# Kernel optimization log

Measured on AMD Instinct MI355X. Metric: run time of the kernel, lower is better.

The kernel has to match this reference:

```python
import math
import jax, jax.numpy as jnp
from jax import lax

D_MODEL = 1024
BATCH = 4
SEQ = 4096
DEPTH = 2
DEC_BATCH = 8
DEC_SEQ = 4096

N_META = 16
N_MIXERS = 2
N_GDN_LAYERS = (DEPTH + 1) // 2
N_MLA_LAYERS = DEPTH // 2
NORM_EPS = 1e-6

GDN_HEADS = 8
GDN_DK = 128
GDN_DV = 256
GDN_CONV = 5
GDN_CHUNK = 64
GDN_QK_WIDTH = GDN_HEADS * GDN_DK
GDN_V_WIDTH = GDN_HEADS * GDN_DV
GDN_CONV_CH = 2 * GDN_QK_WIDTH + GDN_V_WIDTH
GDN_IN = GDN_CONV_CH + GDN_V_WIDTH + 4 * GDN_HEADS

MLA_HEADS = 16
MLA_Q_LORA = 512
MLA_KV_LORA = 256
MLA_NOPE = 128
MLA_ROPE = 64
MLA_DQK = MLA_NOPE + MLA_ROPE
MLA_DV = 128
MLA_V_WIDTH = MLA_HEADS * MLA_DV
MLA_IN = MLA_Q_LORA + MLA_KV_LORA + MLA_ROPE + MLA_V_WIDTH
ROPE_THETA = 10000.0
Q_BLOCK = 128


def _rmsnorm(x, g):
    xf = x.astype(jnp.float32)
    y = xf * lax.rsqrt(jnp.mean(xf * xf, axis=-1, keepdims=True) + NORM_EPS)
    return (y * g.astype(jnp.float32)).astype(x.dtype)


def _l2norm(x):
    xf = x.astype(jnp.float32)
    return xf * lax.rsqrt(jnp.sum(xf * xf, axis=-1, keepdims=True) + NORM_EPS)


def _gated_delta_chunked(q, k, v, beta, g):
    B, T, H, DK = q.shape
    DV = v.shape[-1]
    C = GDN_CHUNK
    N = T // C

    def blk(t):
        t = jnp.moveaxis(t, 2, 1)
        return t.reshape((B, H, N, C) + t.shape[3:])

    q, k, v, beta, g = blk(q), blk(k), blk(v), blk(beta), blk(g)
    gc = jnp.cumsum(g, axis=-1)
    gl = gc[..., -1]
    diff = gc[..., :, None] - gc[..., None, :]
    idx = jnp.arange(C)
    strict = idx[:, None] > idx[None, :]
    incl = idx[:, None] >= idx[None, :]
    decay_strict = jnp.exp(jnp.where(strict, diff, -jnp.inf))
    decay_incl = jnp.exp(jnp.where(incl, diff, -jnp.inf))
    kb = k * beta[..., None]
    a = jnp.einsum('bhnid,bhnjd->bhnij', kb, k) * decay_strict + jnp.eye(C, dtype=q.dtype)
    rhs = jnp.concatenate([v * beta[..., None], kb * jnp.exp(gc)[..., None]], axis=-1)
    sol = lax.linalg.triangular_solve(a, rhs, left_side=True, lower=True, unit_diagonal=True)
    u, w = sol[..., :DV], sol[..., DV:]
    attn = jnp.einsum('bhnid,bhnjd->bhnij', q, k) * decay_incl
    qg = q * jnp.exp(gc)[..., None]
    kd = k * jnp.exp(gl[..., None] - gc)[..., None]

    def step(S, inp):
        qg_c, w_c, u_c, kd_c, attn_c, gl_c = inp
        v_new = u_c - jnp.einsum('bhcd,bhde->bhce', w_c, S)
        o = jnp.einsum('bhcd,bhde->bhce', qg_c, S) + jnp.einsum('bhij,bhje->bhie', attn_c, v_new)
        S = S * jnp.exp(gl_c)[..., None, None] + jnp.einsum('bhcd,bhce->bhde', kd_c, v_new)
        return S, o

    xs = (jnp.moveaxis(qg, 2, 0), jnp.moveaxis(w, 2, 0), jnp.moveaxis(u, 2, 0),
          jnp.moveaxis(kd, 2, 0), jnp.moveaxis(attn, 2, 0), jnp.moveaxis(gl, 2, 0))
    S0 = jnp.zeros((B, H, DK, DV), q.dtype)
    _, o = lax.scan(step, S0, xs)
    o = jnp.moveaxis(o, 0, 2).reshape(B, H, T, DV)
    return jnp.moveaxis(o, 1, 2)


def _pad_seq(t, front, back):
    return jnp.pad(t, ((0, 0), (front, back)) + ((0, 0),) * (t.ndim - 2))


def _bidir_gated_delta(q, k, v, beta, g):
    L = q.shape[1]
    P = (-N_META) % GDN_CHUNK
    fwd = _gated_delta_chunked(_pad_seq(q, P, 0), _pad_seq(k, P, 0), _pad_seq(v, P, 0),
                               _pad_seq(beta[:, :, 0], P, 0), _pad_seq(g[:, :, 0], P, 0))[:, P:]
    qr, kr, vr = jnp.flip(q, 1), jnp.flip(k, 1), jnp.flip(v, 1)
    br, grv = jnp.flip(beta[:, :, 1], 1), jnp.flip(g[:, :, 1], 1)
    bwd = _gated_delta_chunked(_pad_seq(qr, 0, P), _pad_seq(kr, 0, P), _pad_seq(vr, 0, P),
                               _pad_seq(br, 0, P), _pad_seq(grv, 0, P))[:, :L]
    return fwd + jnp.flip(bwd, 1)


def _gdn_mixer(h, w_in, conv_w, a_log, dt_bias, o_norm_g, w_out):
    B, L, _ = h.shape
    proj = h @ w_in
    qkv = proj[..., :GDN_CONV_CH]
    z = proj[..., GDN_CONV_CH:GDN_CONV_CH + GDN_V_WIDTH]
    ba = proj[..., GDN_CONV_CH + GDN_V_WIDTH:].reshape(B, L, 2, 2, GDN_HEADS)
    half = GDN_CONV // 2
    qkv_p = jnp.pad(qkv, ((0, 0), (half, half), (0, 0)))
    conv = qkv_p[:, 0:L] * conv_w[0]
    for j in range(1, GDN_CONV):
        conv = conv + qkv_p[:, j:j + L] * conv_w[j]
    qkv = jax.nn.silu(conv)
    q = _l2norm(qkv[..., :GDN_QK_WIDTH].reshape(B, L, GDN_HEADS, GDN_DK)) * (GDN_DK ** -0.5)
    k = _l2norm(qkv[..., GDN_QK_WIDTH:2 * GDN_QK_WIDTH].reshape(B, L, GDN_HEADS, GDN_DK))
    v = qkv[..., 2 * GDN_QK_WIDTH:].reshape(B, L, GDN_HEADS, GDN_DV).astype(jnp.float32)
    beta = jax.nn.sigmoid(ba[:, :, 0].astype(jnp.float32))
    g = -jnp.exp(a_log.astype(jnp.float32)) * jax.nn.softplus(
        ba[:, :, 1].astype(jnp.float32) + dt_bias.astype(jnp.float32))
    o = _bidir_gated_delta(q, k, v, beta, g)
    o = _rmsnorm(o, o_norm_g).astype(h.dtype)
    y = o.reshape(B, L, GDN_V_WIDTH) * jax.nn.silu(z)
    return y @ w_out


def _rope(x, cos, sin):
    r = x.shape[-1] // 2
    x1, x2 = x[..., :r], x[..., r:]
    return jnp.concatenate([x1 * cos - x2 * sin, x2 * cos + x1 * sin], axis=-1).astype(x.dtype)


def _block_attention(q, k, v):
    B, L, H, Dq = q.shape
    nb = -(-L // Q_BLOCK)
    qp = _pad_seq(q, 0, nb * Q_BLOCK - L)
    qb = jnp.moveaxis(qp.reshape(B, nb, Q_BLOCK, H, Dq), 1, 0)
    scale = Dq ** -0.5

    def one(qblk):
        s = jnp.einsum('bqhd,bkhd->bhqk', qblk, k, preferred_element_type=jnp.float32) * scale
        p = jax.nn.softmax(s, axis=-1)
        return jnp.einsum('bhqk,bkhd->bqhd', p.astype(v.dtype), v)

    o = lax.map(one, qb)
    return jnp.moveaxis(o, 0, 1).reshape(B, nb * Q_BLOCK, H, v.shape[-1])[:, :L]


def _mla_mixer(h, w_in, q_norm_g, kv_norm_g, w_uq, w_ukv, qk_q_g, qk_k_g, w_out):
    B, L, _ = h.shape
    proj = h @ w_in
    o1 = MLA_Q_LORA
    o2 = o1 + MLA_KV_LORA
    o3 = o2 + MLA_ROPE
    cq = _rmsnorm(proj[..., :o1], q_norm_g)
    ckv = _rmsnorm(proj[..., o1:o2], kv_norm_g)
    k_pe = proj[..., o2:o3]
    z = proj[..., o3:]
    q = (cq @ w_uq).reshape(B, L, MLA_HEADS, MLA_DQK)
    kv = (ckv @ w_ukv).reshape(B, L, MLA_HEADS, MLA_NOPE + MLA_DV)
    k_nope, v = kv[..., :MLA_NOPE], kv[..., MLA_NOPE:]
    k = jnp.concatenate([k_nope, jnp.broadcast_to(k_pe[:, :, None, :], (B, L, MLA_HEADS, MLA_ROPE))], axis=-1)
    q = _rmsnorm(q, qk_q_g)
    k = _rmsnorm(k, qk_k_g)
    pos = jnp.arange(L, dtype=jnp.float32)
    inv = ROPE_THETA ** (-jnp.arange(0, MLA_ROPE, 2, dtype=jnp.float32) / MLA_ROPE)
    ang = pos[:, None] * inv[None, :]
    cos = jnp.cos(ang)[:, None, :]
    sin = jnp.sin(ang)[:, None, :]
    q = jnp.concatenate([q[..., :MLA_NOPE], _rope(q[..., MLA_NOPE:], cos, sin)], axis=-1)
    k = jnp.concatenate([k[..., :MLA_NOPE], _rope(k[..., MLA_NOPE:], cos, sin)], axis=-1)
    o = _block_attention(q, k, v)
    y = o.reshape(B, L, MLA_V_WIDTH) * jax.nn.silu(z)
    return y @ w_out


def _trunk(x, meta_tokens, ln_g, gdn_w_in, gdn_conv_w, gdn_a_log, gdn_dt_bias, gdn_o_norm_g, gdn_w_out,
           mla_w_in, mla_q_norm_g, mla_kv_norm_g, mla_w_uq, mla_w_ukv, mla_qk_q_g, mla_qk_k_g, mla_w_out):
    B = x.shape[0]
    meta = jnp.broadcast_to(meta_tokens[None].astype(x.dtype), (B, N_META, D_MODEL))
    h = jnp.concatenate([meta, x], axis=1)
    for i in range(DEPTH):
        hn = _rmsnorm(h, ln_g[i])
        j = i // N_MIXERS
        if i % N_MIXERS == 0:
            out = _gdn_mixer(hn, gdn_w_in[j], gdn_conv_w[j], gdn_a_log[j], gdn_dt_bias[j],
                             gdn_o_norm_g[j], gdn_w_out[j])
        else:
            out = _mla_mixer(hn, mla_w_in[j], mla_q_norm_g[j], mla_kv_norm_g[j], mla_w_uq[j],
                             mla_w_ukv[j], mla_qk_q_g[j], mla_qk_k_g[j], mla_w_out[j])
        h = h + out
    return h[:, N_META:]


def setup_inputs(seed: int = 0) -> dict:
    key = jax.random.key(seed)
    ks = jax.random.split(key, 20)
    f32 = jnp.float32

    def nrm(k, shape, scale):
        return jax.random.normal(k, shape, f32) * scale

    def gain(k, shape):
        return 1.0 + 0.02 * jax.random.normal(k, shape, f32)

    dt = jnp.exp(jax.random.uniform(ks[6], (N_GDN_LAYERS, 2, GDN_HEADS), f32,
                                    math.log(0.001), math.log(0.1)))
    dt_bias = dt + jnp.log(-jnp.expm1(-dt))
    a_log = jnp.log(jax.random.uniform(ks[5], (N_GDN_LAYERS, 2, GDN_HEADS), f32, 1.0, 16.0))
    return {
        'x_prompt': nrm(ks[0], (BATCH, SEQ, D_MODEL), 1.0),
        'x_sample': nrm(ks[1], (DEC_BATCH, DEC_SEQ, D_MODEL), 1.0),
        'meta_tokens': nrm(ks[2], (N_META, D_MODEL), 1.0),
        'ln_g': gain(ks[3], (DEPTH, D_MODEL)),
# ... rest of the reference not shown
```

## Files before the change

### kernel.hip

```cpp
#include <hip/hip_runtime.h>
#include <hip/hip_cooperative_groups.h>
#include <cstdio>
#include <cstdint>
namespace cg = cooperative_groups;

typedef unsigned short u16;
typedef __bf16 bf2_t __attribute__((ext_vector_type(2)));
typedef float f2_t __attribute__((ext_vector_type(2)));
using bf16x8 = __attribute__((ext_vector_type(8))) short;
using s16x4  = __attribute__((ext_vector_type(4))) short;
using f32x16 = __attribute__((ext_vector_type(16))) float;
using f32x4  = __attribute__((ext_vector_type(4))) float;
using u32x4  = __attribute__((ext_vector_type(4))) unsigned;
using u32x2  = __attribute__((ext_vector_type(2))) unsigned;
#define DI __device__ __forceinline__
#define SBAR() __builtin_amdgcn_sched_barrier(0)

DI unsigned pk2(float a, float b) { f2_t v = {a, b}; bf2_t r = __builtin_convertvector(v, bf2_t); return __builtin_bit_cast(unsigned, r); }
DI u16 f2bf(float a) { return (u16)(pk2(a, 0.f) & 0xffffu); }
DI float bf2f(u16 v) { return __uint_as_float(((unsigned)v) << 16); }
DI float bflo(unsigned v) { return __uint_as_float(v << 16); }
DI float bfhi(unsigned v) { return __uint_as_float(v & 0xffff0000u); }
DI int otid() { int t = __builtin_amdgcn_workitem_id_x(); asm volatile("" : "+v"(t)); return t; }
DI int crow(int r, int hi) { return (r & 3) + 8 * (r >> 2) + 4 * hi; }
// ... 258 lines not shown
#pragma unroll
    for (int r = 0; r < 16; ++r) {
#pragma unroll
      for (int m = 16; m >= 1; m >>= 1) ss[r] += __shfl_xor(ss[r], m, 64);
    }
    float gc[6];
#pragma unroll
    for (int b = 0; b < 6; ++b) gc[b] = gq[b * 32 + r32];
#pragma unroll
    for (int r = 0; r < 16; ++r) {
      const int row = m0 + crow(r, hi); const int seq = row / TP, rr = row % TP; int pos = rr - PADR; pos = pos < 0 ? 0 : pos;
      const float rs = rsqrtf(ss[r] * (1.f / 192.f) + EPS);
      const float c = rope[pos * 64 + r32], s = rope[pos * 64 + 32 + r32];
      float x[6];
#pragma unroll
      for (int b = 0; b < 6; ++b) x[b] = acc[0][b][r] * rs * gc[b];
      const float x1 = x[4] * c - x[5] * s, x2 = x[5] * c + x[4] * s; x[4] = x1; x[5] = x2;
      u16* dst = Q + ((long)(seq * 16 + head) * TP + rr) * 192;
#pragma unroll
      for (int b = 0; b < 6; ++b) dst[b * 32 + r32] = f2bf(x[b]);
    }
  } };

struct EpiKV { const float *rowst, *gk, *kper; u16 *Kd, *Vd;
  DI void operator()(f32x16 (&acc)[1][4], int m0, int n0, int lane) const {
    const int r32 = lane & 31, hi = lane >> 5, head = n0 >> 8, isv = (n0 >> 7) & 1;
    if (isv) {
#pragma unroll
      for (int r = 0; r < 16; ++r) {
        const int row = m0 + crow(r, hi); const int seq = row / TP, rr = row % TP; const float rk = rowst[row * 4 + 1];
        u16* vd = Vd + ((long)(seq * 16 + head) * TP + rr) * 128;
#pragma unroll
        for (int b = 0; b < 4; ++b) vd[b * 32 + r32] = f2bf(acc[0][b][r] * rk);
      }
      return;
    }
    float ss[16];
#pragma unroll
    for (int r = 0; r < 16; ++r) {
      const int row = m0 + crow(r, hi); const float rk = rowst[row * 4 + 1]; float s = 0.f;
#pragma unroll
      for (int b = 0; b < 4; ++b) { acc[0][b][r] *= rk; s += acc[0][b][r] * acc[0][b][r]; }
      ss[r] = s;
    }
#pragma unroll
    for (int r = 0; r < 16; ++r) {
#pragma unroll
      for (int m = 16; m >= 1; m >>= 1) ss[r] += __shfl_xor(ss[r], m, 64);
    }
    float gc[4];
#pragma unroll
    for (int b = 0; b < 4; ++b) gc[b] = gk[b * 32 + r32];
#pragma unroll
    for (int r = 0; r < 16; ++r) {
      const int row = m0 + crow(r, hi); const int seq = row / TP, rr = row % TP;
      const float rs = rsqrtf((ss[r] + rowst[row * 4 + 2]) * (1.f / 192.f) + EPS);
      u16* kd = Kd + ((long)(seq * 16 + head) * TP + rr) * 192;
#pragma unroll
      for (int b = 0; b < 4; ++b) kd[b * 32 + r32] = f2bf(acc[0][b][r] * rs * gc[b]);
      kd[128 + r32] = f2bf(kper[(long)row * 64 + r32] * rs);
      kd[160 + r32] = f2bf(kper[(long)row * 64 + 32 + r32] * rs);
    }
  } };

struct EpiMout { float* out; int g;
  DI void operator()(f32x16 (&acc)[2][2], int m0, int n0, int lane) const {
    const int r32 = lane & 31, hi = lane >> 5;
#pragma unroll
    for (int a = 0; a < 2; ++a)
#pragma unroll
      for (int r = 0; r < 16; ++r) {
        const int row = m0 + a * 32 + crow(r, hi);
        const int seq = row / TP, rr = row % TP, pos = rr - PADR, sg = g * GS + seq;
        if (pos < 16) continue;
        float* dst = out + ((long)sg * SEQ + pos - 16) * D;
#pragma unroll
        for (int b = 0; b < 2; ++b) { const int col = n0 + b * 32 + r32; dst[col] += acc[a][b][r]; }
      }
  } };

template <int WM, int WN, int MT, int NT, class Epi>
DI void gemm_phase(const u16* A, int lda, const u16* Bt, int ldb, int K, int Npad, char* lds, const Epi& epi) {
  constexpr int BM = WM * MT * 32, BN = WN * NT * 32;
  const int nM = GR / BM, nN = Npad / BN;
  for (int t = blockIdx.x; t < nM * nN; t += gridDim.x) {
    const int tm = t % nM, tn = t / nM;
    gemm_tile<WM, WN, MT, NT, Epi>(A, lda, Bt, ldb, K, tm * BM, tn * BN, lds, epi);
  }
}

DI void phase_chunk(const Params& p, char* lds) {
  u16* P = (u16*)(p.ws + OFF_P); const u16* HALO = (const u16*)(p.ws + OFF_HALO);
  const float* BA = (const float*)(p.ws + OFF_BA); float* SCg = (float*)(p.ws + OFF_SC);
  u16* TQg = (u16*)(p.ws + OFF_TQ); u16* KTg = (u16*)(p.ws + OFF_KT);
  char* Qs = lds; char* Ks = lds + 16384; float* M0 = (float*)(lds + 32768);
  float* sbeta = (float*)(lds + 98304); float* sg = sbeta + 128; float* sgc = sg + 128;
  const int tid0 = otid();
  for (int item = blockIdx.x; item < GS * 8 * NCHUNK; item += gridDim.x) {
    int tid = tid0; asm volatile("" : "+v"(tid));
    const int lane = tid & 63, wid = tid >> 6, cp = tid & 255, rh = tid >> 8, part = (tid >> 6) & 3;
    const int ch = cp * 2;
    const int chunk = item % NCHUNK, h = (item / NCHUNK) % 8, seq = item / (NCHUNK * 8);
    const int col = ch < 128 ? h * 128 + ch : (ch < 256 ? 1024 + h * 128 + (ch - 128) : 2048 + h * 256 + (ch - 256));
    const int R0 = seq * TP + chunk * 64, cg_ = seq * NCHUNK + chunk;
    unsigned outv[32];
    {
      float w0[5], w1[5];
#pragma unroll
      for (int j = 0; j < 5; ++j) { w0[j] = p.g_conv[j * 4096 + col]; w1[j] = p.g_conv[j * 4096 + col + 1]; }
      unsigned x[36];
#pragma unroll
      for (int i = 0; i < 36; ++i) {
        const int rr = rh * 32 + i - 2;
        unsigned v = 0u;
        if (rr >= 0 && rr < 64) v = *(const unsigned*)(P + (long)(R0 + rr) * 4096 + col);
        else if (rr < 0) { if (cg_ > 0) v = *(const unsigned*)(HALO + ((long)(cg_ - 1) * 4 + 2 + (rr + 2)) * 4096 + col); }
        else { if (cg_ + 1 < GS * NCHUNK) v = *(const unsigned*)(HALO + ((long)(cg_ + 1) * 4 + (rr - 64)) * 4096 + col); }
        x[i] = v;
      }
#pragma unroll
      for (int o = 0; o < 32; ++o) {
        float a0 = 0.f, a1 = 0.f;
#pragma unroll
        for (int j = 0; j < 5; ++j) { a0 += w0[j] * bflo(x[o + j]); a1 += w1[j] * bfhi(x[o + j]); }
        a0 = silu(a0); a1 = silu(a1);
        if (part < 2) {
          float ss = wave_sum(a0 * a0 + a1 * a1);
          float sc = rsqrtf(ss + EPS) * (part == 0 ? 0.08838834764831845f : 1.f);
          a0 *= sc; a1 *= sc;
        }
        const int row = rh * 32 + o;
        if (chunk == 0 && row < PADR) { a0 = 0.f; a1 = 0.f; }
        outv[o] = pk2(a0, a1);
        if ((o & 3) == 3) SBAR();
      }
    }
    __syncthreads();
#pragma unroll
    for (int o = 0; o < 32; ++o) *(unsigned*)(P + (long)(R0 + rh * 32 + o) * 4096 + col) = outv[o];
    if (part < 2) {
      char* dstT = part == 0 ? Qs : Ks; const int chl = ch - part * 128;
#pragma unroll
      for (int o = 0; o < 32; ++o) { const int row = rh * 32 + o;
        *(unsigned*)(dstT + row * 256 + ((((chl >> 3) ^ (row & 7))) << 4) + (chl & 7) * 2) = outv[o]; }
      if (part == 1) {
        u16* kt = KTg + ((long)(seq * 8 + h) * NCHUNK + chunk) * 8192 + (long)chl * 64 + rh * 32;
#pragma unroll
        for (int q4 = 0; q4 < 4; ++q4) {
          u32x4 lo, hi4;
#pragma unroll
          for (int e = 0; e < 4; ++e) { const unsigned a = outv[q4 * 8 + 2 * e], b = outv[q4 * 8 + 2 * e + 1];
            lo[e] = (a & 0xffffu) | (b << 16); hi4[e] = (a >> 16) | (b & 0xffff0000u); }
          *(u32x4*)(kt + q4 * 8) = lo; *(u32x4*)(kt + 64 + q4 * 8) = hi4;
          SBAR();
        }
      }
    }
    if (tid < 128) {
      const int r = tid & 63, dir = tid >> 6; const long row = R0 + r;
      const float b = BA[row * 32 + dir * 8 + h], a = BA[row * 32 + 16 + dir * 8 + h];
      float beta = 1.f / (1.f + __expf(-b));
      float xx = a + p.g_dtb[dir * 8 + h];
      float sp = xx > 20.f ? xx : __logf(1.f + __expf(xx));
      float gg = -__expf(p.g_alog[dir * 8 + h]) * sp;
      if (chunk == 0 && r < PADR) { beta = 0.f; gg = 0.f; }
      float gc = gg;
#pragma unroll
      for (int off = 1; off < 64; off <<= 1) {
        const float up = __shfl_up(gc, off, 64), dn = __shfl_down(gc, off, 64);
        if (dir == 0) { if (r >= off) gc += up; } else { if (r + off < 64) gc += dn; }
      }
      const float gl = __shfl(gc, dir == 0 ? 63 : 0, 64);
      sbeta[dir * 64 + r] = beta; sgc[dir * 64 + r] = gc;
      f32x4 st = {beta, __expf(gc), __expf(gl - gc), __expf(gl)};
      *(f32x4*)(SCg + ((long)((seq * 8 + h) * 2 + dir) * TP + chunk * 64 + r) * 4) = st;
    }
    __syncthreads();
    {
      const int kind = wid >> 2, qi = (wid >> 1) & 1, qj = wid & 1;
      int r32 = lane & 31, hi = lane >> 5;
      asm volatile("" : "+v"(r32), "+v"(hi));
      const char* At = kind ? Qs : Ks;
      f32x16 acc;
#pragma unroll
      for (int r = 0; r < 16; ++r) acc[r] = 0.f;
#pragma unroll
      for (int ks = 0; ks < 8; ++ks) {
        const int c = ks * 2 + hi; const int ra = qi * 32 + r32, rb = qj * 32 + r32;
        bf16x8 af = *(const bf16x8*)(At + ra * 256 + ((c ^ (ra & 7)) << 4));
        bf16x8 bfr = *(const bf16x8*)(Ks + rb * 256 + ((c ^ (rb & 7)) << 4));
        acc = __builtin_amdgcn_mfma_f32_32x32x16_bf16(af, bfr, acc, 0, 0, 0);
        if (ks & 1) SBAR();
      }
      const int j = qj * 32 + r32;
      u16* Ag0 = TQg + ((long)((seq * 8 + h) * 2 + 0) * NCHUNK + chunk) * 8192 + 4096;
      u16* Ag1 = TQg + ((long)((seq * 8 + h) * 2 + 1) * NCHUNK + chunk) * 8192 + 4096;
      const float gj0 = sgc[j], gj1 = sgc[64 + j];
#pragma unroll
      for (int r = 0; r < 16; ++r) {
        const int i = qi * 32 + crow(r, hi);
        const float e0 = __expf(fminf(sgc[i] - gj0, 0.f)), e1 = __expf(fminf(sgc[64 + i] - gj1, 0.f));
        if (kind == 0) {
          M0[i * 64 + j] = j < i ? sbeta[i] * acc[r] * e0 : 0.f;
          M0[4096 + (63 - i) * 64 + (63 - j)] = j > i ? sbeta[64 + i] * acc[r] * e1 : 0.f;
        } else {
          Ag0[i * 64 + j] = f2bf(j <= i ? acc[r] * e0 : 0.f);
          Ag1[i * 64 + j] = f2bf(j >= i ? acc[r] * e1 : 0.f);
        }
        SBAR();
      }
    }
    __syncthreads();
    if (wid < 2) {
      const int d = wid; const float* M = M0 + d * 4096; float* Tl = M0 + 8192 + d * 4096;
#pragma unroll 4
      for (int a = 0; a < 64; ++a) Tl[a * 64 + lane] = 0.f;
#pragma unroll 1
      for (int a = 0; a < 64; ++a) {
        float acc = (a == lane) ? 1.f : 0.f;
        const int nb4 = (a + 3) >> 2;
#pragma unroll 2
        for (int b4 = 0; b4 < nb4; ++b4) {
          const f32x4 m = *(const f32x4*)(M + a * 64 + b4 * 4);
          acc -= m[0] * Tl[(b4 * 4 + 0) * 64 + lane]; acc -= m[1] * Tl[(b4 * 4 + 1) * 64 + lane];
          acc -= m[2] * Tl[(b4 * 4 + 2) * 64 + lane]; acc -= m[3] * Tl[(b4 * 4 + 3) * 64 + lane];
        }
        Tl[a * 64 + lane] = acc;
      }
      u16* Tg = TQg + ((long)((seq * 8 + h) * 2 + d) * NCHUNK + chunk) * 8192;
#pragma unroll 4
      for (int a = 0; a < 64; ++a) {
        const float tv = Tl[a * 64 + lane];
        if (d == 0) Tg[a * 64 + lane] = f2bf(tv); else Tg[(63 - a) * 64 + (63 - lane)] = f2bf(tv);
      }
    }
  }
}

DI bf16x8 pack8(f32x4 a, f32x4 b) { u32x4 w = {pk2(a[0], a[1]), pk2(a[2], a[3]), pk2(b[0], b[1]), pk2(b[2], b[3])}; return __builtin_bit_cast(bf16x8, w); }
DI bf16x8 ld_frag(const char* ptr) { u32x2 lo = *(const u32x2*)ptr; u32x2 hi = *(const u32x2*)(ptr + 32); u32x4 w = {lo[0], lo[1], hi[0], hi[1]}; return __builtin_bit_cast(bf16x8, w); }
#define MFMA16(a, b, c) __builtin_amdgcn_mfma_f32_16x16x32_bf16((a), (b), (c), 0, 0, 0)
constexpr int SB_Q = 0, SB_K = 17408, SB_KT = 34816, SB_T = 53248, SB_A = 62464, SB_V = 71680, SB_SC = 79872, SB_SIZE = 80896;

DI void scan_load(const Params& p, int seq, int h, int dir, int dvq, int cc, char* B, int lt) {
  const u16* P = (const u16*)(p.ws + OFF_P);
  const long R0 = (long)seq * TP + cc * 64;
  const u16* Pq = P + R0 * 4096 + h * 128; const u16* Pk = Pq + 1024; const u16* Pv = P + R0 * 4096 + 2048 + h * 256 + dvq * 64;
  const u16* KTg = (const u16*)(p.ws + OFF_KT) + ((long)(seq * 8 + h) * NCHUNK + cc) * 8192;
  const u16* Tg = (const u16*)(p.ws + OFF_TQ) + ((long)((seq * 8 + h) * 2 + dir) * NCHUNK + cc) * 8192;
  const float* SCg = (const float*)(p.ws + OFF_SC) + ((long)((seq * 8 + h) * 2 + dir) * TP + cc * 64) * 4;
  u32x4 rq[4], rk[4], rkt[4], rt[2], ra[2], rv[2]; f32x4 rs = {0.f, 0.f, 0.f, 0.f};
#pragma unroll
  for (int i = 0; i < 4; ++i) { const int e = lt + 256 * i, row = e >> 4, c = e & 15;
    rq[i] = *(const u32x4*)(Pq + (long)row * 4096 + c * 8); rk[i] = *(const u32x4*)(Pk + (long)row * 4096 + c * 8); }
#pragma unroll
  for (int i = 0; i < 4; ++i) { const int e = lt + 256 * i, row = e >> 3, c = e & 7; rkt[i] = *(const u32x4*)(KTg + row * 64 + c * 8); }
#pragma unroll
  for (int i = 0; i < 2; ++i) { const int e = lt + 256 * i, row = e >> 3, c = e & 7;
    rt[i] = *(const u32x4*)(Tg + row * 64 + c * 8); ra[i] = *(const u32x4*)(Tg + 4096 + row * 64 + c * 8);
    rv[i] = *(const u32x4*)(Pv + (long)row * 4096 + c * 8); }
  if (lt < 64) rs = *(const f32x4*)(SCg + lt * 4);
#pragma unroll
  for (int i = 0; i < 4; ++i) { const int e = lt + 256 * i, row = e >> 4, c = e & 15;
    *(u32x4*)(B + SB_Q + row * 272 + c * 16) = rq[i]; *(u32x4*)(B + SB_K + row * 272 + c * 16) = rk[i]; }
#pragma unroll
  for (int i = 0; i < 4; ++i) { const int e = lt + 256 * i, row = e >> 3, c = e & 7; *(u32x4*)(B + SB_KT + row * 144 + c * 16) = rkt[i]; }
#pragma unroll
  for (int i = 0; i < 2; ++i) { const int e = lt + 256 * i, row = e >> 3, c = e & 7;
    *(u32x4*)(B + SB_T + row * 144 + c * 16) = rt[i]; *(u32x4*)(B + SB_A + row * 144 + c * 16) = ra[i];
    *(u32x4*)(B + SB_V + row * 128 + c * 16) = rv[i]; }
  if (lt < 64) *(f32x4*)(B + SB_SC + lt * 16) = rs;
}

DI void phase_scan(const Params& p, char* lds) {
  for (int item = blockIdx.x; item < GS * 8 * 2 * 4; item += gridDim.x) {
    const int tid = otid(), wid = tid >> 6, lane = tid & 63, n = lane & 15, quad = lane >> 4;
    const int dvq = item & 3, dir = (item >> 2) & 1, h = (item >> 3) & 7, seq = item >> 6;
    u16* O = (u16*)(p.ws + (dir ? OFF_OB : OFF_OF));
    f32x4 S[8];
#pragma unroll
    for (int t = 0; t < 8; ++t) S[t] = (f32x4){0.f, 0.f, 0.f, 0.f};
    __syncthreads();
    if (wid >= 4) scan_load(p, seq, h, dir, dvq, dir ? NCHUNK - 1 : 0, lds, tid - 256);
    __syncthreads();
#pragma unroll 1
    for (int c = 0; c < NCHUNK; ++c) {
      const int cc = dir ? NCHUNK - 1 - c : c;
      if (wid >= 4) {
        if (c + 1 < NCHUNK) scan_load(p, seq, h, dir, dvq, dir ? NCHUNK - 2 - c : c + 1, lds + ((c + 1) & 1) * SB_SIZE, tid - 256);
      } else {
        const char* B = lds + (c & 1) * SB_SIZE;
        const long R0 = (long)seq * TP + cc * 64;
        bf16x8 Sb[4];
#pragma unroll
        for (int ks = 0; ks < 4; ++ks) Sb[ks] = pack8(S[2 * ks], S[2 * ks + 1]);
        f32x4 KS[4], QS[4];
#pragma unroll
        for (int mt = 0; mt < 4; ++mt) {
          KS[mt] = (f32x4){0.f, 0.f, 0.f, 0.f}; QS[mt] = (f32x4){0.f, 0.f, 0.f, 0.f};
#pragma unroll
          for (int ks = 0; ks < 4; ++ks) {
            const int off = (16 * mt + n) * 272 + 64 * ks + 8 * quad;
            KS[mt] = MFMA16(ld_frag(B + SB_K + off), Sb[ks], KS[mt]);
            QS[mt] = MFMA16(ld_frag(B + SB_Q + off), Sb[ks], QS[mt]);
          }
        }
        f32x4 rhs[4], egc[4], ekd[4]; float egl = 1.f;
#pragma unroll
        for (int mt = 0; mt < 4; ++mt)
#pragma unroll
          for (int i = 0; i < 4; ++i) {
            const int row = 16 * mt + 4 * quad + i;
            const f32x4 sc = *(const f32x4*)(B + SB_SC + row * 16);
            const float v = bf2f(*(const u16*)(B + SB_V + row * 128 + (wid * 16 + n) * 2));
            egc[mt][i] = sc[1]; ekd[mt][i] = sc[2]; egl = sc[3];
            rhs[mt][i] = sc[0] * (v - sc[1] * KS[mt][i]);
          }
        bf16x8 Rb[2];
#pragma unroll
        for (int k2 = 0; k2 < 2; ++k2) Rb[k2] = pack8(rhs[2 * k2], rhs[2 * k2 + 1]);
        f32x4 VN[4];
#pragma unroll
        for (int mt = 0; mt < 4; ++mt) {
          VN[mt] = (f32x4){0.f, 0.f, 0.f, 0.f};
#pragma unroll
          for (int k2 = 0; k2 < 2; ++k2) VN[mt] = MFMA16(ld_frag(B + SB_T + (16 * mt + n) * 144 + 64 * k2 + 8 * quad), Rb[k2], VN[mt]);
        }
        bf16x8 Vb[2], Vd[2];
#pragma unroll
        for (int k2 = 0; k2 < 2; ++k2) {
          Vb[k2] = pack8(VN[2 * k2], VN[2 * k2 + 1]);
          Vd[k2] = pack8(VN[2 * k2] * ekd[2 * k2], VN[2 * k2 + 1] * ekd[2 * k2 + 1]);
        }
#pragma unroll
        for (int mt = 0; mt < 4; ++mt) {
          f32x4 o = QS[mt] * egc[mt];
#pragma unroll
          for (int k2 = 0; k2 < 2; ++k2) o = MFMA16(ld_frag(B + SB_A + (16 * mt + n) * 144 + 64 * k2 + 8 * quad), Vb[k2], o);
#pragma unroll
          for (int i = 0; i < 4; ++i) O[(R0 + 16 * mt + 4 * quad + i) * 2048 + h * 256 + dvq * 64 + wid * 16 + n] = f2bf(o[i]);
        }
#pragma unroll
        for (int t = 0; t < 8; ++t) {
          S[t] = S[t] * egl;
#pragma unroll
          for (int k2 = 0; k2 < 2; ++k2) S[t] = MFMA16(ld_frag(B + SB_KT + (16 * t + n) * 144 + 64 * k2 + 8 * quad), Vd[k2], S[t]);
        }
      }
      __syncthreads();
    }
  }
}

DI void phase_gate(const Params& p) {
  u16* OFp = (u16*)(p.ws + OFF_OF); const u16* OBp = (const u16*)(p.ws + OFF_OB); const u16* Z = (const u16*)(p.ws + OFF_Z);
  const int lane = otid() & 63, wv = otid() >> 6;
  for (int it = blockIdx.x * 8 + wv; it < GR * 8; it += gridDim.x * 8) {
    const long off = (long)it * 256 + lane * 4;
    u32x2 a = *(const u32x2*)(OFp + off), b = *(const u32x2*)(OBp + off), z = *(const u32x2*)(Z + off);
    float o0 = bflo(a[0]) + bflo(b[0]), o1 = bfhi(a[0]) + bfhi(b[0]), o2 = bflo(a[1]) + bflo(b[1]), o3 = bfhi(a[1]) + bfhi(b[1]);
    float ss = wave_sum(o0 * o0 + o1 * o1 + o2 * o2 + o3 * o3);
    float rs = rsqrtf(ss * (1.f / 256.f) + EPS);
    u32x2 w = {pk2(o0 * rs * silu(bflo(z[0])), o1 * rs * silu(bfhi(z[0]))), pk2(o2 * rs * silu(bflo(z[1])), o3 * rs * silu(bfhi(z[1])))};
    *(u32x2*)(OFp + off) = w;
  }
}

DI void phase_rowstats(const Params& p) {
  const u16* CQ = (const u16*)(p.ws + OFF_CQ); const u16* CKV = (const u16*)(p.ws + OFF_CKV); const float* KPE = (const float*)(p.ws + OFF_KPE);
  float* rowst = (float*)(p.ws + OFF_ROWST); float* kper = (float*)(p.ws + OFF_KPER); const float* rope = (const float*)(p.ws + OFF_ROPE);
  const int lane = otid() & 63, wv = otid() >> 6;
  for (int row = blockIdx.x * 8 + wv; row < GR; row += gridDim.x * 8) {
    u32x4 q = *(const u32x4*)(CQ + (long)row * 512 + lane * 8);
    float sq = 0.f;
#pragma unroll
    for (int j = 0; j < 4; ++j) { float a = bflo(q[j]), b = bfhi(q[j]); sq += a * a + b * b; }
    u32x2 kv = *(const u32x2*)(CKV + (long)row * 256 + lane * 4);
    float sk = 0.f;
#pragma unroll
    for (int j = 0; j < 2; ++j) { float a = bflo(kv[j]), b = bfhi(kv[j]); sk += a * a + b * b; }
    const float kp = KPE[(long)row * 64 + lane];
    sq = wave_sum(sq); sk = wave_sum(sk); const float sp = wave_sum(kp * kp);
    const float val = kp * p.m_kg[128 + lane];
    const float oth = __shfl_xor(val, 32, 64);
    int pos = row % TP - PADR; pos = pos < 0 ? 0 : pos;
    const int i = lane & 31; const float c = rope[pos * 64 + i], s = rope[pos * 64 + 32 + i];
    kper[(long)row * 64 + lane] = lane < 32 ? val * c - oth * s : val * c + oth * s;
    if (lane == 0) { f32x4 st = {rsqrtf(sq * (1.f / 512.f) + EPS), rsqrtf(sk * (1.f / 256.f) + EPS), sp, 0.f}; *(f32x4*)(rowst + (long)row * 4) = st; }
  }
}

constexpr float ATT_SCALE = 0.07216878364870322f;
constexpr float ATT_THR = 8.f;
constexpr int SHM_V = 64 * 128 * 2, SHM_K = 64 * 192 * 2;
DI int v_st(int k, int c) { const int kk = (k & ~0xC) | ((k & 4) << 1) | ((k & 8) >> 1); return ((kk >> 3) * 4 + (c >> 5)) * 512 + ((kk & 7) * 32 + (c & 31)) * 2; }
DI int v_rd_base(int lane) { return ((lane & 3) << 3) | (((lane >> 2) & 3) << 6) | (((lane >> 4) & 1) << 5) | (((lane >> 5) & 1) << 8); }
constexpr int v_rd_off(int d0, int ks, int half) { return d0 * 512 + ks * 4096 + half * 2048; }
template <int OFF> DI s16x4 tr_read(int vb) {
  s16x4 r; asm volatile("ds_read_b64_tr_b16 %0, %1 offset:%2" : "=&v"(r) : "v"(vb), "i"(OFF) : "memory"); return r;
}
template <int D0> DI void pv_one(f32x16& od, int vb, bf16x8 pa0, bf16x8 pa1, bf16x8 pa2, bf16x8 pa3) {
  const s16x4 l0 = tr_read<v_rd_off(D0, 0, 0)>(vb), h0 = tr_read<v_rd_off(D0, 0, 1)>(vb), l1 = tr_read<v_rd_off(D0, 1, 0)>(vb), h1 = tr_read<v_rd_off(D0, 1, 1)>(vb);
  const s16x4 l2 = tr_read<v_rd_off(D0, 2, 0)>(vb), h2 = tr_read<v_rd_off(D0, 2, 1)>(vb), l3 = tr_read<v_rd_off(D0, 3, 0)>(vb), h3 = tr_read<v_rd_off(D0, 3, 1)>(vb);
  asm volatile("s_waitcnt lgkmcnt(0)" ::: "memory"); SBAR();
#define PKV(L, H) (bf16x8){L[0], L[1], L[2], L[3], H[0], H[1], H[2], H[3]}
  od = __builtin_amdgcn_mfma_f32_32x32x16_bf16(pa0, PKV(l0, h0), od, 0, 0, 0);
  od = __builtin_amdgcn_mfma_f32_32x32x16_bf16(pa1, PKV(l1, h1), od, 0, 0, 0);
  od = __builtin_amdgcn_mfma_f32_32x32x16_bf16(pa2, PKV(l2, h2), od, 0, 0, 0);
  od = __builtin_amdgcn_mfma_f32_32x32x16_bf16(pa3, PKV(l3, h3), od, 0, 0, 0);
#undef PKV
}

DI void attn_item(const u16* __restrict__ Qb, const u16* __restrict__ Kh, const u16* __restrict__ Vh, int q0,
                  u16* __restrict__ Yb, const u16* __restrict__ Zb, char* lds) {
  const int tid = otid(), wid = tid >> 6, lane = tid & 63, r32 = lane & 31, hi = lane >> 5;
  char* V_lds = lds; char* K_lds = lds + 2 * SHM_V;
  float* wsf = (float*)(lds + 2 * SHM_V + 2 * SHM_K) + wid * 64; float* li_l = wsf; float* al_l = wsf + 32;
  constexpr float C = ATT_SCALE * 1.4426950408889634f;
  float m_reg = -1e30f, l_reg = 0.f;
  f32x16 o[4];
#pragma unroll
  for (int d = 0; d < 4; ++d)
#pragma unroll
    for (int r = 0; r < 16; ++r) o[d][r] = 0.f;
  bf16x8 qr[12];
  const int qrow = q0 + wid * 32 + r32;
#pragma unroll
  for (int d0 = 0; d0 < 12; ++d0) {
    bf16x8 z = {0, 0, 0, 0, 0, 0, 0, 0};
    qr[d0] = qrow < TP ? *(const bf16x8*)(Qb + (long)qrow * 192 + d0 * 16 + hi * 8) : z;
  }
  const int sr = tid >> 4, sc = (tid & 15) * 8, vst0 = v_st(sr, sc), vst1 = v_st(32 + sr, sc);
  const int vb0 = (int)(uintptr_t)V_lds + v_rd_base(lane);
  u32x4 kst[3], vst[2];
#define KLOAD(k0) do { _Pragma("unroll") for (int i = 0; i < 3; ++i) { int q = tid + 512 * i; int row = q / 24, c = q % 24; \
      kst[i] = *(const u32x4*)(Kh + (long)((k0) + row) * 192 + c * 8); } } while (0)
#define VLOAD(k0) do { vst[0] = *(const u32x4*)(Vh + (long)((k0) + sr) * 128 + sc); vst[1] = *(const u32x4*)(Vh + (long)((k0) + 32 + sr) * 128 + sc); } while (0)
#define KWRITE(b) do { _Pragma("unroll") for (int i = 0; i < 3; ++i) { int q = tid + 512 * i; int row = q / 24, c = q % 24; \
      *(u32x4*)(K_lds + (b) * SHM_K + row * 384 + ((c * 16) ^ ((row & 7) << 4))) = kst[i]; } } while (0)
#define VWRITE(b) do { *(u32x4*)(V_lds + (b) * SHM_V + vst0) = vst[0]; *(u32x4*)(V_lds + (b) * SHM_V + vst1) = vst[1]; } while (0)
  constexpr int NT = TP / 64;
  __syncthreads();
  KLOAD(0); VLOAD(0); KWRITE(0); VWRITE(0); VLOAD(64);
  __syncthreads();
#pragma unroll 1
  for (int j = 0; j < NT; ++j) {
    const int cur = j & 1;
    f32x16 p0, p1;
#pragma unroll
    for (int r = 0; r < 16; ++r) { p0[r] = 0.f; p1[r] = 0.f; }
    const char* Kc = K_lds + cur * SHM_K;
#pragma unroll
    for (int d0 = 0; d0 < 12; ++d0) {
      const int cb = (d0 * 16 + hi * 8) * 2;
      bf16x8 b0 = *(const bf16x8*)(Kc + r32 * 384 + (cb ^ ((r32 & 7) << 4)));
      bf16x8 b1 = *(const bf16x8*)(Kc + (32 + r32) * 384 + (cb ^ ((r32 & 7) << 4)));
      p0 = __builtin_amdgcn_mfma_f32_32x32x16_bf16(b0, qr[d0], p0, 0, 0, 0);
      p1 = __builtin_amdgcn_mfma_f32_32x32x16_bf16(b1, qr[d0], p1, 0, 0, 0);
      if ((d0 & 1) == 1) SBAR();
    }
    if (j + 1 < NT) { VWRITE(cur ^ 1); KLOAD((j + 1) * 64); }
    if (j == 0) {
#pragma unroll
      for (int r = 0; r < 16; ++r) p0[r] = -1e30f;
#pragma unroll
      for (int r = 0; r < 8; ++r) p1[r] = -1e30f;
    }
    float pmax = p0[0];
#pragma unroll
    for (int r = 1; r < 16; ++r) pmax = fmaxf(pmax, p0[r]);
#pragma unroll
    for (int r = 0; r < 16; ++r) pmax = fmaxf(pmax, p1[r]);
    { auto rr = __builtin_amdgcn_permlane32_swap(__float_as_uint(pmax), __float_as_uint(pmax), false, false);
      pmax = fmaxf(__uint_as_float(rr[0]), __uint_as_float(rr[1])); }
    float mn, alpha;
    if (__all(pmax - m_reg <= ATT_THR / ATT_SCALE)) { mn = m_reg; alpha = 1.f; }
    else { mn = fmaxf(m_reg, pmax); alpha = __builtin_amdgcn_exp2f((m_reg - mn) * C); m_reg = mn; }
    if (__any(alpha < 1.f)) {
      if (hi == 0) al_l[r32] = alpha;
      asm volatile("s_waitcnt lgkmcnt(0)" ::: "memory");
#pragma unroll
      for (int r = 0; r < 16; ++r) { const float a = al_l[crow(r, hi)];
#pragma unroll
        for (int d = 0; d < 4; ++d) o[d][r] *= a; }
    }
    const float mnC = -mn * C;
    float ps = 0.f;
#pragma unroll
    for (int r = 0; r < 16; ++r) { p0[r] = __builtin_amdgcn_exp2f(fmaf(p0[r], C, mnC)); p1[r] = __builtin_amdgcn_exp2f(fmaf(p1[r], C, mnC)); ps += p0[r] + p1[r]; }
    { auto rr = __builtin_amdgcn_permlane32_swap(__float_as_uint(ps), __float_as_uint(ps), false, false);
      ps = __uint_as_float(rr[0]) + __uint_as_float(rr[1]); }
    l_reg = l_reg * alpha + ps;
    bf16x8 pa0, pa1, pa2, pa3;
#define PK4(PP, BASE, OUT) do { unsigned a0 = pk2(PP[BASE + 0], PP[BASE + 1]), a1 = pk2(PP[BASE + 2], PP[BASE + 3]); \
    unsigned b0 = pk2(PP[BASE + 4], PP[BASE + 5]), b1 = pk2(PP[BASE + 6], PP[BASE + 7]); \
    auto r0 = __builtin_amdgcn_permlane32_swap(a0, b0, false, false); auto r1 = __builtin_amdgcn_permlane32_swap(a1, b1, false, false); \
    u32x4 w = {r0[0], r1[0], r0[1], r1[1]}; OUT = __builtin_bit_cast(bf16x8, w); } while (0)
    PK4(p0, 0, pa0); PK4(p0, 8, pa1); PK4(p1, 0, pa2); PK4(p1, 8, pa3);
#undef PK4
    const int vb = vb0 + cur * SHM_V;
    pv_one<0>(o[0], vb, pa0, pa1, pa2, pa3); pv_one<1>(o[1], vb, pa0, pa1, pa2, pa3);
    pv_one<2>(o[2], vb, pa0, pa1, pa2, pa3); pv_one<3>(o[3], vb, pa0, pa1, pa2, pa3);
    if (j + 1 < NT) { KWRITE(cur ^ 1); if (j + 2 < NT) VLOAD((j + 2) * 64); }
    __syncthreads();
  }
#undef KLOAD
#undef VLOAD
#undef KWRITE
#undef VWRITE
  if (hi == 0) li_l[r32] = l_reg;
  asm volatile("s_waitcnt lgkmcnt(0)" ::: "memory");
#pragma unroll
  for (int r = 0; r < 16; ++r) {
    const int orow = q0 + wid * 32 + crow(r, hi);
    const float rl = 1.f / li_l[crow(r, hi)];
    if (orow < TP) {
#pragma unroll
      for (int d0 = 0; d0 < 4; ++d0) {
        const long off = (long)orow * 2048 + d0 * 32 + r32;
        Yb[off] = f2bf(o[d0][r] * rl * silu(bf2f(Zb[off])));
      }
    }
  }
}

DI void phase_attn(const Params& p, char* lds) {
  const u16* QM = (const u16*)(p.ws + OFF_QM); const u16* KM = (const u16*)(p.ws + OFF_KM); const u16* VM = (const u16*)(p.ws + OFF_VM);
  u16* Y = (u16*)(p.ws + OFF_Y); const u16* Z = (const u16*)(p.ws + OFF_Z);
  const int b = blockIdx.x, x = b & 7, lb = b >> 3;
  if (gridDim.x == 256) {
    for (int it = 0; it < 5; ++it) {
      int pair, qb;
      if (it < 4) { pair = x + 8 * (2 * it + (lb >> 4)); qb = lb & 15; }
      else { if (b >= 64) break; pair = b; qb = 16; }
      const int seq = pair >> 4, head = pair & 15;
      attn_item(QM + (long)pair * TP * 192, KM + (long)pair * TP * 192, VM + (long)pair * TP * 128, qb * 256,
                Y + (long)seq * TP * 2048 + head * 128, Z + (long)seq * TP * 2048 + head * 128, lds);
    }
  } else {
    for (int item = b; item < 64 * 17; item += gridDim.x) {
      const int pair = item / 17, qb = item % 17; const int seq = pair >> 4, head = pair & 15;
      attn_item(QM + (long)pair * TP * 192, KM + (long)pair * TP * 192, VM + (long)pair * TP * 128, qb * 256,
                Y + (long)seq * TP * 2048 + head * 128, Z + (long)seq * TP * 2048 + head * 128, lds);
    }
  }
}


#define XB_TMO      128
#define XB_XCNT(j)  (256  + 64 * (j))
#define XB_XSUB(j)  (1280 + 64 * (j))
#define XB_XGEN(j)  (2304 + 64 * (j))
#define XB_TOP      3328
#define XB_TOPGEN   3392
#define XCD_BAR_WORDS 3456
#define XB_SPIN_CAP (1u << 18)
#define LAS __attribute__((address_space(3)))
DI unsigned xb_ld(unsigned* p)              { return __hip_atomic_load(p, __ATOMIC_RELAXED, __HIP_MEMORY_SCOPE_AGENT); }
DI unsigned xb_add(unsigned* p, unsigned v) { return __hip_atomic_fetch_add(p, v, __ATOMIC_RELAXED, __HIP_MEMORY_SCOPE_AGENT); }
DI unsigned xb_xcc_id() { return (unsigned)__builtin_amdgcn_s_getreg((3 << 11) | 20) & 0xFu; }
#define XB_SPIN(cond, bar) do { unsigned _sp = 0; while (cond) { __builtin_amdgcn_s_sleep(1); \
    if ((++_sp & 255u) == 0u) { if (xb_ld(&(bar)[XB_TMO])) break; if (_sp > XB_SPIN_CAP) { atomicAdd(&(bar)[XB_TMO], 1u); break; } } } } while (0)
struct XcdBarrier { unsigned* bar; unsigned x; volatile LAS unsigned* st; };
DI XcdBarrier xcd_barrier_post(unsigned* bar, volatile LAS unsigned* st) {
  XcdBarrier b; b.bar = bar; b.x = xb_xcc_id(); b.st = st;
  if (__builtin_amdgcn_workitem_id_x() == 0) (void)xb_add(&bar[XB_XCNT(b.x)], 1u);
  return b;
}
DI void xcd_barrier_complete(unsigned* bar, unsigned x, unsigned& nloc, unsigned& nx) {
  const unsigned G = gridDim.x * gridDim.y * gridDim.z;
  unsigned sum, cnt, mine, sp = 0u;
  for (;;) {
    sum = 0u; cnt = 0u; mine = 0u;
#pragma unroll
    for (unsigned j = 0; j < 16; ++j) { const unsigned c = xb_ld(&bar[XB_XCNT(j)]); sum += c; cnt += (c > 0u) ? 1u : 0u; mine = (j == x) ? c : mine; }
    if (sum == G) break;
    __builtin_amdgcn_s_sleep(1);
    if ((++sp & 255u) == 0u) { if (xb_ld(&bar[XB_TMO])) break; if (sp > XB_SPIN_CAP) { atomicAdd(&bar[XB_TMO], 1u); break; } }
  }
  nloc = mine > 0u ? mine : 1u; nx = cnt > 0u ? cnt : 1u;
}
DI void xcd_barrier(const XcdBarrier& b) {
  asm volatile("s_waitcnt vmcnt(0)" ::: "memory");
  __syncthreads();
  if (__builtin_amdgcn_workitem_id_x() == 0) {
    unsigned* bar = b.bar;
// ... 96 lines not shown
```

Baseline: 9.225 ms.

## Triple-buffer attention K/V, pipeline LDS reads, block triangular solve, remap tiles

Moves attention to a three-stage K/V LDS ring that prefetches tile j+2 while computing tile j. It also software-pipelines the K-fragment reads against the QK MFMAs using sched_group_barrier, and interleaves the transposed V reads with the PV MFMAs using partial lgkmcnt waits. The chunk-phase triangular inverse now processes four rows per step, which cuts LDS reads of T and exposes more ILP. GEMM tiles and scan items are remapped for a 256-block grid so neighbouring blocks share panels and heads, likely aiming at cache locality across XCDs. The larger LDS footprint may reduce occupancy or overflow the LDS budget.

```diff
diff --git a/kernel.hip b/kernel.hip
--- a/kernel.hip
+++ b/kernel.hip
@@ -364,10 +364,23 @@
 template <int WM, int WN, int MT, int NT, class Epi>
 DI void gemm_phase(const u16* A, int lda, const u16* Bt, int ldb, int K, int Npad, char* lds, const Epi& epi) {
   constexpr int BM = WM * MT * 32, BN = WN * NT * 32;
-  const int nM = GR / BM, nN = Npad / BN;
-  for (int t = blockIdx.x; t < nM * nN; t += gridDim.x) {
-    const int tm = t % nM, tn = t / nM;
-    gemm_tile<WM, WN, MT, NT, Epi>(A, lda, Bt, ldb, K, tm * BM, tn * BN, lds, epi);
+  constexpr int nM = GR / BM;
+  const int nN = Npad / BN, total = nM * nN;
+  if (gridDim.x == 256 && nM == 65) {
+    const int x = blockIdx.x & 7, lb = blockIdx.x >> 3, full = 64 * nN;
+    for (int i = 0;; ++i) {
+      const int L = (i * 8 + x) * 32 + lb;
+      if (L >= total) break;
+      int tm, tn;
+      if (L < full) { const int panel = L / (4 * nN), w = L % (4 * nN); tn = w >> 2; tm = panel * 4 + (w & 3); }
+      else { tm = 64; tn = L - full; }
+      gemm_tile<WM, WN, MT, NT, Epi>(A, lda, Bt, ldb, K, tm * BM, tn * BN, lds, epi);
+    }
+  } else {
+    for (int t = blockIdx.x; t < total; t += gridDim.x) {
+      const int tm = t % nM, tn = t / nM;
+      gemm_tile<WM, WN, MT, NT, Epi>(A, lda, Bt, ldb, K, tm * BM, tn * BN, lds, epi);
+    }
   }
 }
 
@@ -495,19 +508,24 @@
     __syncthreads();
     if (wid < 2) {
       const int d = wid; const float* M = M0 + d * 4096; float* Tl = M0 + 8192 + d * 4096;
-#pragma unroll 4
-      for (int a = 0; a < 64; ++a) Tl[a * 64 + lane] = 0.f;
 #pragma unroll 1
-      for (int a = 0; a < 64; ++a) {
-        float acc = (a == lane) ? 1.f : 0.f;
-        const int nb4 = (a + 3) >> 2;
+      for (int a0 = 0; a0 < 64; a0 += 4) {
+        float c0 = (a0 + 0 == lane) ? 1.f : 0.f, c1 = (a0 + 1 == lane) ? 1.f : 0.f, c2 = (a0 + 2 == lane) ? 1.f : 0.f, c3 = (a0 + 3 == lane) ? 1.f : 0.f;
+        const float* Mr = M + a0 * 64;
 #pragma unroll 2
-        for (int b4 = 0; b4 < nb4; ++b4) {
-          const f32x4 m = *(const f32x4*)(M + a * 64 + b4 * 4);
-          acc -= m[0] * Tl[(b4 * 4 + 0) * 64 + lane]; acc -= m[1] * Tl[(b4 * 4 + 1) * 64 + lane];
-          acc -= m[2] * Tl[(b4 * 4 + 2) * 64 + lane]; acc -= m[3] * Tl[(b4 * 4 + 3) * 64 + lane];
+        for (int b = 0; b < a0; b += 4) {
+          const f32x4 m0 = *(const f32x4*)(Mr + b), m1 = *(const f32x4*)(Mr + 64 + b), m2 = *(const f32x4*)(Mr + 128 + b), m3 = *(const f32x4*)(Mr + 192 + b);
+          const float t0 = Tl[(b + 0) * 64 + lane], t1 = Tl[(b + 1) * 64 + lane], t2 = Tl[(b + 2) * 64 + lane], t3 = Tl[(b + 3) * 64 + lane];
+          c0 -= m0[0] * t0 + m0[1] * t1 + m0[2] * t2 + m0[3] * t3;
+          c1 -= m1[0] * t0 + m1[1] * t1 + m1[2] * t2 + m1[3] * t3;
+          c2 -= m2[0] * t0 + m2[1] * t1 + m2[2] * t2 + m2[3] * t3;
+          c3 -= m3[0] * t0 + m3[1] * t1 + m3[2] * t2 + m3[3] * t3;
         }
-        Tl[a * 64 + lane] = acc;
+        const f32x4 d1 = *(const f32x4*)(Mr + 64 + a0), d2 = *(const f32x4*)(Mr + 128 + a0), d3 = *(const f32x4*)(Mr + 192 + a0);
+        c1 -= d1[0] * c0;
+        c2 -= d2[0] * c0 + d2[1] * c1;
+        c3 -= d3[0] * c0 + d3[1] * c1 + d3[2] * c2;
+        Tl[(a0 + 0) * 64 + lane] = c0; Tl[(a0 + 1) * 64 + lane] = c1; Tl[(a0 + 2) * 64 + lane] = c2; Tl[(a0 + 3) * 64 + lane] = c3;
       }
       u16* Tg = TQg + ((long)((seq * 8 + h) * 2 + d) * NCHUNK + chunk) * 8192;
 #pragma unroll 4
@@ -557,7 +575,9 @@
 DI void phase_scan(const Params& p, char* lds) {
   for (int item = blockIdx.x; item < GS * 8 * 2 * 4; item += gridDim.x) {
     const int tid = otid(), wid = tid >> 6, lane = tid & 63, n = lane & 15, quad = lane >> 4;
-    const int dvq = item & 3, dir = (item >> 2) & 1, h = (item >> 3) & 7, seq = item >> 6;
+    int dvq = item & 3, tri = item >> 2;
+    if (gridDim.x == 256) { const int x = item & 7, lb = item >> 3; dvq = lb & 3; tri = x + 8 * (lb >> 2); }
+    const int dir = tri & 1, h = (tri >> 1) & 7, seq = tri >> 4;
     u16* O = (u16*)(p.ws + (dir ? OFF_OB : OFF_OF));
     f32x4 S[8];
 #pragma unroll
@@ -681,23 +701,30 @@
 template <int OFF> DI s16x4 tr_read(int vb) {
   s16x4 r; asm volatile("ds_read_b64_tr_b16 %0, %1 offset:%2" : "=&v"(r) : "v"(vb), "i"(OFF) : "memory"); return r;
 }
-template <int D0> DI void pv_one(f32x16& od, int vb, bf16x8 pa0, bf16x8 pa1, bf16x8 pa2, bf16x8 pa3) {
-  const s16x4 l0 = tr_read<v_rd_off(D0, 0, 0)>(vb), h0 = tr_read<v_rd_off(D0, 0, 1)>(vb), l1 = tr_read<v_rd_off(D0, 1, 0)>(vb), h1 = tr_read<v_rd_off(D0, 1, 1)>(vb);
-  const s16x4 l2 = tr_read<v_rd_off(D0, 2, 0)>(vb), h2 = tr_read<v_rd_off(D0, 2, 1)>(vb), l3 = tr_read<v_rd_off(D0, 3, 0)>(vb), h3 = tr_read<v_rd_off(D0, 3, 1)>(vb);
-  asm volatile("s_waitcnt lgkmcnt(0)" ::: "memory"); SBAR();
+#define RD8(D0, X) do { X##0 = tr_read<v_rd_off(D0, 0, 0)>(vb); X##1 = tr_read<v_rd_off(D0, 0, 1)>(vb); X##2 = tr_read<v_rd_off(D0, 1, 0)>(vb); X##3 = tr_read<v_rd_off(D0, 1, 1)>(vb); \
+    X##4 = tr_read<v_rd_off(D0, 2, 0)>(vb); X##5 = tr_read<v_rd_off(D0, 2, 1)>(vb); X##6 = tr_read<v_rd_off(D0, 3, 0)>(vb); X##7 = tr_read<v_rd_off(D0, 3, 1)>(vb); } while (0)
 #define PKV(L, H) (bf16x8){L[0], L[1], L[2], L[3], H[0], H[1], H[2], H[3]}
-  od = __builtin_amdgcn_mfma_f32_32x32x16_bf16(pa0, PKV(l0, h0), od, 0, 0, 0);
-  od = __builtin_amdgcn_mfma_f32_32x32x16_bf16(pa1, PKV(l1, h1), od, 0, 0, 0);
-  od = __builtin_amdgcn_mfma_f32_32x32x16_bf16(pa2, PKV(l2, h2), od, 0, 0, 0);
-  od = __builtin_amdgcn_mfma_f32_32x32x16_bf16(pa3, PKV(l3, h3), od, 0, 0, 0);
+#define MM4(OD, X) do { OD = __builtin_amdgcn_mfma_f32_32x32x16_bf16(pa0, PKV(X##0, X##1), OD, 0, 0, 0); OD = __builtin_amdgcn_mfma_f32_32x32x16_bf16(pa1, PKV(X##2, X##3), OD, 0, 0, 0); \
+    OD = __builtin_amdgcn_mfma_f32_32x32x16_bf16(pa2, PKV(X##4, X##5), OD, 0, 0, 0); OD = __builtin_amdgcn_mfma_f32_32x32x16_bf16(pa3, PKV(X##6, X##7), OD, 0, 0, 0); } while (0)
+DI void pv_all(f32x16* o, int vb, bf16x8 pa0, bf16x8 pa1, bf16x8 pa2, bf16x8 pa3) {
+  s16x4 a0, a1, a2, a3, a4, a5, a6, a7, b0, b1, b2, b3, b4, b5, b6, b7;
+  RD8(0, a); RD8(1, b);
+  asm volatile("s_waitcnt lgkmcnt(8)" ::: "memory"); SBAR(); MM4(o[0], a); SBAR();
+  RD8(2, a);
+  asm volatile("s_waitcnt lgkmcnt(8)" ::: "memory"); SBAR(); MM4(o[1], b); SBAR();
+  RD8(3, b);
+  asm volatile("s_waitcnt lgkmcnt(8)" ::: "memory"); SBAR(); MM4(o[2], a); SBAR();
+  asm volatile("s_waitcnt lgkmcnt(0)" ::: "memory"); SBAR(); MM4(o[3], b); SBAR();
+}
+#undef RD8
+#undef MM4
 #undef PKV
-}
 
 DI void attn_item(const u16* __restrict__ Qb, const u16* __restrict__ Kh, const u16* __restrict__ Vh, int q0,
                   u16* __restrict__ Yb, const u16* __restrict__ Zb, char* lds) {
   const int tid = otid(), wid = tid >> 6, lane = tid & 63, r32 = lane & 31, hi = lane >> 5;
-  char* V_lds = lds; char* K_lds = lds + 2 * SHM_V;
-  float* wsf = (float*)(lds + 2 * SHM_V + 2 * SHM_K) + wid * 64; float* li_l = wsf; float* al_l = wsf + 32;
+  char* V_lds = lds; char* K_lds = lds + 3 * SHM_V;
+  float* wsf = (float*)(lds + 3 * SHM_V + 3 * SHM_K) + wid * 64; float* li_l = wsf; float* al_l = wsf + 32;
   constexpr float C = ATT_SCALE * 1.4426950408889634f;
   float m_reg = -1e30f, l_reg = 0.f;
   f32x16 o[4];
@@ -723,25 +750,37 @@
 #define VWRITE(b) do { *(u32x4*)(V_lds + (b) * SHM_V + vst0) = vst[0]; *(u32x4*)(V_lds + (b) * SHM_V + vst1) = vst[1]; } while (0)
   constexpr int NT = TP / 64;
   __syncthreads();
-  KLOAD(0); VLOAD(0); KWRITE(0); VWRITE(0); VLOAD(64);
+  KLOAD(0); VLOAD(0); KWRITE(0); VWRITE(0); KLOAD(64); VLOAD(64); KWRITE(1); VWRITE(1);
   __syncthreads();
+  int bcur = 0, bnext2 = 2;
 #pragma unroll 1
   for (int j = 0; j < NT; ++j) {
-    const int cur = j & 1;
+    if (j + 2 < NT) { KLOAD((j + 2) * 64); VLOAD((j + 2) * 64); }
     f32x16 p0, p1;
 #pragma unroll
     for (int r = 0; r < 16; ++r) { p0[r] = 0.f; p1[r] = 0.f; }
-    const char* Kc = K_lds + cur * SHM_K;
-#pragma unroll
-    for (int d0 = 0; d0 < 12; ++d0) {
-      const int cb = (d0 * 16 + hi * 8) * 2;
-      bf16x8 b0 = *(const bf16x8*)(Kc + r32 * 384 + (cb ^ ((r32 & 7) << 4)));
-      bf16x8 b1 = *(const bf16x8*)(Kc + (32 + r32) * 384 + (cb ^ ((r32 & 7) << 4)));
-      p0 = __builtin_amdgcn_mfma_f32_32x32x16_bf16(b0, qr[d0], p0, 0, 0, 0);
-      p1 = __builtin_amdgcn_mfma_f32_32x32x16_bf16(b1, qr[d0], p1, 0, 0, 0);
-      if ((d0 & 1) == 1) SBAR();
-    }
-    if (j + 1 < NT) { VWRITE(cur ^ 1); KLOAD((j + 1) * 64); }
+    const char* Kc = K_lds + bcur * SHM_K;
+    {
+      const int swz = (r32 & 7) << 4;
+      const char* Kr0 = Kc + r32 * 384; const char* Kr1 = Kc + (32 + r32) * 384;
+      bf16x8 kf[2][4];
+#define KFLOAD(G, S) do { const int cb0 = ((2 * (G)) * 16 + hi * 8) * 2, cb1 = ((2 * (G) + 1) * 16 + hi * 8) * 2; \
+        kf[S][0] = *(const bf16x8*)(Kr0 + (cb0 ^ swz)); kf[S][1] = *(const bf16x8*)(Kr1 + (cb0 ^ swz)); \
+        kf[S][2] = *(const bf16x8*)(Kr0 + (cb1 ^ swz)); kf[S][3] = *(const bf16x8*)(Kr1 + (cb1 ^ swz)); } while (0)
+      KFLOAD(0, 0);
+#pragma unroll
+      for (int g = 0; g < 6; ++g) {
+        if (g + 1 < 6) { if (g & 1) KFLOAD(g + 1, 0); else KFLOAD(g + 1, 1); }
+        p0 = __builtin_amdgcn_mfma_f32_32x32x16_bf16(kf[g & 1][0], qr[2 * g], p0, 0, 0, 0);
+        p1 = __builtin_amdgcn_mfma_f32_32x32x16_bf16(kf[g & 1][1], qr[2 * g], p1, 0, 0, 0);
+        p0 = __builtin_amdgcn_mfma_f32_32x32x16_bf16(kf[g & 1][2], qr[2 * g + 1], p0, 0, 0, 0);
+        p1 = __builtin_amdgcn_mfma_f32_32x32x16_bf16(kf[g & 1][3], qr[2 * g + 1], p1, 0, 0, 0);
+        __builtin_amdgcn_sched_group_barrier(0x100, 4, 0);
+        __builtin_amdgcn_sched_group_barrier(0x008, 4, 0);
+        SBAR();
+      }
+#undef KFLOAD
+    }
     if (j == 0) {
 #pragma unroll
       for (int r = 0; r < 16; ++r) p0[r] = -1e30f;
@@ -780,10 +819,10 @@
     u32x4 w = {r0[0], r1[0], r0[1], r1[1]}; OUT = __builtin_bit_cast(bf16x8, w); } while (0)
     PK4(p0, 0, pa0); PK4(p0, 8, pa1); PK4(p1, 0, pa2); PK4(p1, 8, pa3);
 #undef PK4
-    const int vb = vb0 + cur * SHM_V;
-    pv_one<0>(o[0], vb, pa0, pa1, pa2, pa3); pv_one<1>(o[1], vb, pa0, pa1, pa2, pa3);
-    pv_one<2>(o[2], vb, pa0, pa1, pa2, pa3); pv_one<3>(o[3], vb, pa0, pa1, pa2, pa3);
-    if (j + 1 < NT) { KWRITE(cur ^ 1); if (j + 2 < NT) VLOAD((j + 2) * 64); }
+    const int vb = vb0 + bcur * SHM_V;
+    pv_all(o, vb, pa0, pa1, pa2, pa3);
+    if (j + 2 < NT) { KWRITE(bnext2); VWRITE(bnext2); }
+    bcur = (bcur == 2) ? 0 : bcur + 1; bnext2 = (bnext2 == 2) ? 0 : bnext2 + 1;
     __syncthreads();
   }
 #undef KLOAD
```

Result: faster. 8.332 ms (-9.7%).
